# Kernel tuning notes

Hardware: AMD Instinct MI355X
Metric: run time of the kernel (lower is better)

## Reference

```python
import math
import jax, jax.numpy as jnp
from jax import lax

D_MODEL = 1024
BATCH = 32
SEQ = 2048
DEPTH = 2

GRID_W = 64
CTX_LEN = 256
MIX_W = D_MODEL
D_FF = 4 * D_MODEL
N_EVEN = (DEPTH + 1) // 2
N_ODD = DEPTH // 2
DEEPNORM_ALPHA = (2.0 * DEPTH) ** 0.25
DEEPNORM_BETA = (8.0 * DEPTH) ** -0.25
LN_EPS = 1e-5
N_MOD = 6

HY_W = MIX_W // 2
HY_SHORT = 3
HY_BANDS = 16
HY_PE_DIM = 2 * HY_BANDS + 1
HY_FFN = 64
HY_DECAY_MIN = -math.log(1e-2) / 1.5
HY_DECAY_MAX = -math.log(1e-2) / 0.3

HEAD_DIM = 64
SWA_HEADS = (MIX_W - HY_W) // HEAD_DIM
SWA_KV_HEADS = 2
SWA_GROUP = SWA_HEADS // SWA_KV_HEADS
WINDOW = 128
SWA_BLOCK = 128
ROPE_BASE = 10000.0

E_HY_COLS = 3 * HY_W
E_Q_COLS = SWA_HEADS * HEAD_DIM
E_KV_COLS = SWA_KV_HEADS * HEAD_DIM
E_IN_COLS = E_HY_COLS + E_Q_COLS + 2 * E_KV_COLS

RW_HEAD = 64
RW_W = MIX_W // 2
RW_HEADS = RW_W // RW_HEAD
RW_DECAY_LORA = 64
RW_AAA_LORA = 64
RW_GATE_LORA = 128
RW_GN_EPS = 64e-5
RW_COLS = 3 * RW_W + 2 * RW_DECAY_LORA + 2 * RW_AAA_LORA + RW_GATE_LORA

DN_HEAD = 128
DN_W = MIX_W - RW_W
DN_HEADS = DN_W // DN_HEAD
DN_SHORT = 3
DN_CHUNK = 64
DN_COLS = 4 * DN_W + 4 * DN_HEADS
O_IN_COLS = RW_COLS + DN_COLS


F32 = jnp.float32


def layer_norm(x, g, b):
    xf = x.astype(F32)
    mu = jnp.mean(xf, -1, keepdims=True)
    var = jnp.mean(jnp.square(xf - mu), -1, keepdims=True)
    return ((xf - mu) * lax.rsqrt(var + LN_EPS) * g + b).astype(x.dtype)


def l2_normalize(t, eps=1e-6):
    tf = t.astype(F32)
    return tf * lax.rsqrt(jnp.sum(tf * tf, -1, keepdims=True) + eps)


def centred_conv(u, w):
    width = w.shape[0]
    pad = width // 2
    L = u.shape[1]
    up = jnp.pad(u, ((0, 0), (pad, pad), (0, 0)))
    out = up[:, 0:L] * w[0]
    for j in range(1, width):
        out = out + up[:, j:j + L] * w[j]
    return out


def sq_relu_mlp(h, w1, w2):
    return jnp.square(jax.nn.relu(h @ w1)) @ w2


def hyena_filters(L, w1, b1, w2, b2, freq, w3, decay):
    t = jnp.arange(L, dtype=F32)
    t_norm = t / max(L - 1, 1)
    bands = jnp.linspace(1e-4, HY_BANDS - 1, HY_BANDS, dtype=F32)
    ang = 2.0 * math.pi * t[:, None] * bands[None, :] / L
    pe = jnp.concatenate([t_norm[:, None], jnp.cos(ang), -jnp.sin(ang)], axis=-1)
    h = jnp.sin(freq * (pe @ w1 + b1))
    h = jnp.sin(freq * (h @ w2 + b2))
    h = (h @ w3) * jnp.exp(-t_norm[:, None] * jnp.abs(decay))
    return h[:, :HY_W], h[:, HY_W:]


def bidir_long_conv(u, h_fwd, h_bwd, bias):
    L = u.shape[1]
    k = jnp.concatenate([h_fwd, jnp.zeros_like(h_fwd[:1]), h_bwd[:0:-1]], axis=0)
    uf = jnp.fft.rfft(u.astype(F32), n=2 * L, axis=1)
    kf = jnp.fft.rfft(k.astype(F32), n=2 * L, axis=0)
    y = jnp.fft.irfft(uf * kf[None], n=2 * L, axis=1)[:, :L]
    return (y + u.astype(F32) * bias).astype(u.dtype)


def hyena_mixer(p, conv_w, w1, b1, w2, b2, freq, w3, decay, bias):
    z = centred_conv(p, conv_w)
    x0, x1, v = jnp.split(z, 3, axis=-1)
    h_f, h_b = hyena_filters(p.shape[1], w1, b1, w2, b2, freq, w3, decay)
    return x0 * bidir_long_conv(x1 * v, h_f, h_b, bias)


def axial_rope(t):
    L = t.shape[1]
    pos = jnp.arange(L, dtype=jnp.int32)
    half = HEAD_DIM // 2
    quarter = half // 2
    inv_freq = ROPE_BASE ** (-jnp.arange(quarter, dtype=F32) / quarter)
    tf = t.astype(F32)

    def rot(u, p):
        ang = p.astype(F32)[:, None] * inv_freq[None, :]
        cos = jnp.cos(ang)[None, :, None, :]
        sin = jnp.sin(ang)[None, :, None, :]
        u1, u2 = u[..., :quarter], u[..., quarter:]
        return jnp.concatenate([u1 * cos - u2 * sin, u1 * sin + u2 * cos], axis=-1)

    out = jnp.concatenate([rot(tf[..., :half], pos // GRID_W), rot(tf[..., half:], pos % GRID_W)], axis=-1)
    return out.astype(t.dtype)


def sink_softmax(s, sink):
    sk = sink.astype(F32)[None, :, :, None, None]
    m = jnp.maximum(jnp.max(s, -1, keepdims=True), sk)
    p = jnp.exp(s - m)
    return p / (jnp.sum(p, -1, keepdims=True) + jnp.exp(sk - m))


def windowed_attention_latent(q, k, v, kc, vc, sink):
    bsz, L = q.shape[0], q.shape[1]
    n_blk = L // SWA_BLOCK
    span = SWA_BLOCK + 2 * WINDOW
    scale = HEAD_DIM ** -0.5
    kp = jnp.pad(k, ((0, 0), (WINDOW, WINDOW), (0, 0), (0, 0)))
    vp = jnp.pad(v, ((0, 0), (WINDOW, WINDOW), (0, 0), (0, 0)))

    def one_block(b):
        start = b * SWA_BLOCK
        qb = lax.dynamic_slice_in_dim(q, start, SWA_BLOCK, axis=1)
        kb = lax.dynamic_slice_in_dim(kp, start, span, axis=1)
        vb = lax.dynamic_slice_in_dim(vp, start, span, axis=1)
        qpos = start + jnp.arange(SWA_BLOCK)
        kpos = start - WINDOW + jnp.arange(span)
        ok = (jnp.abs(qpos[:, None] - kpos[None, :]) <= WINDOW) & (kpos[None, :] >= 0) & (kpos[None, :] < L)
        s_loc = jnp.einsum('bqhgd,bkhd->bhgqk', qb, kb).astype(F32) * scale
        s_loc = jnp.where(ok, s_loc, -jnp.inf)
        s_ctx = jnp.einsum('bqhgd,bchd->bhgqc', qb, kc).astype(F32) * scale
        p = sink_softmax(jnp.concatenate([s_loc, s_ctx], axis=-1), sink).astype(v.dtype)
        return (jnp.einsum('bhgqk,bkhd->bqhgd', p[..., :span], vb)
                + jnp.einsum('bhgqc,bchd->bqhgd', p[..., span:], vc))

    o = lax.map(one_block, jnp.arange(n_blk))
    return jnp.moveaxis(o, 0, 1).reshape(bsz, L, SWA_HEADS * HEAD_DIM)


def context_attention(qc, kc, vc, sink):
    bsz, Lc = qc.shape[0], qc.shape[1]
    s = jnp.einsum('bqhgd,bchd->bhgqc', qc, kc).astype(F32) * (HEAD_DIM ** -0.5)
    p = sink_softmax(s, sink).astype(vc.dtype)
    return jnp.einsum('bhgqc,bchd->bqhgd', p, vc).reshape(bsz, Lc, SWA_HEADS * HEAD_DIM)


def split_swa(p):
    bsz, L = p.shape[0], p.shape[1]
    o1 = E_HY_COLS
    o2 = o1 + E_Q_COLS
    o3 = o2 + E_KV_COLS
    q = p[..., o1:o2].reshape(bsz, L, SWA_HEADS, HEAD_DIM)
    k = p[..., o2:o3].reshape(bsz, L, SWA_KV_HEADS, HEAD_DIM)
    v = p[..., o3:].reshape(bsz, L, SWA_KV_HEADS, HEAD_DIM)
    return q, k, v


def even_mixer(h_lat, h_ctx, w_in, w_out, hy_conv, hy_w1, hy_b1, hy_w2, hy_b2, hy_freq, hy_w3,
               hy_decay, hy_bias, sink, ctx_out):
    bsz, L = h_lat.shape[0], h_lat.shape[1]
    Lc = h_ctx.shape[1]
    p_lat = h_lat @ w_in
    p_ctx = h_ctx @ w_in
    sink_g = sink.reshape(SWA_KV_HEADS, SWA_GROUP)
    q, k, v = split_swa(p_lat)
    qc, kc, vc = split_swa(p_ctx)
    q = axial_rope(q).reshape(bsz, L, SWA_KV_HEADS, SWA_GROUP, HEAD_DIM)
    k = axial_rope(k)
    y_a = hyena_mixer(p_lat[..., :E_HY_COLS], hy_conv, hy_w1, hy_b1, hy_w2, hy_b2, hy_freq, hy_w3,
                      hy_decay, hy_bias)
    y_b = windowed_attention_latent(q, k, v, kc, vc, sink_g)
    y_lat = jnp.concatenate([y_a, y_b], axis=-1) @ w_out
    if not ctx_out:
        return y_lat, None
    yc_a = hyena_mixer(p_ctx[..., :E_HY_COLS], hy_conv, hy_w1, hy_b1, hy_w2, hy_b2, hy_freq, hy_w3,
                       hy_decay, hy_bias)
    yc_b = context_attention(qc.reshape(bsz, Lc, SWA_KV_HEADS, SWA_GROUP, HEAD_DIM), kc, vc, sink_g)
    y_ctx = jnp.concatenate([yc_a, yc_b], axis=-1) @ w_out
    return y_lat, y_ctx


def _heads(t):
    return t.astype(F32).reshape(t.shape[0], t.shape[1], RW_HEADS, RW_HEAD)


def rwkv7_features(p, mu, w0, w2, a0, a2, g2, k_k, k_a):
    bsz, L = p.shape[0], p.shape[1]
    pp = jnp.pad(p, ((0, 0), (1, 1), (0, 0)))
    p = p + mu * (0.5 * (pp[:, :-2] + pp[:, 2:]) - p)
    o1, o2, o3 = RW_W, 2 * RW_W, 3 * RW_W
    o4 = o3 + 2 * RW_DECAY_LORA
    o5 = o4 + 2 * RW_AAA_LORA
    r, k, v = p[..., :o1], p[..., o1:o2], p[..., o2:o3]
    wd = p[..., o3:o4].reshape(bsz, L, 2, RW_DECAY_LORA)
    ad = p[..., o4:o5].reshape(bsz, L, 2, RW_AAA_LORA)
    gd = p[..., o5:]
    w_log = -jax.nn.softplus(-(w0 + jnp.einsum('bldr,drc->bldc', jnp.tanh(wd), w2))) - 0.5
    decay = jnp.exp(-jnp.exp(w_log.astype(F32)))
    a = jax.nn.sigmoid(a0 + jnp.einsum('bldr,drc->bldc', ad, a2))
    g = jax.nn.sigmoid(gd) @ g2
    kk = l2_normalize((k * k_k).reshape(bsz, L, RW_HEADS, RW_HEAD)).reshape(bsz, L, RW_W)
    k_dir = k[:, :, None] * (1.0 + (a - 1.0) * k_a)
    b_dir = kk[:, :, None] * a
    return r, v, g, kk, decay, k_dir, b_dir


def rwkv7_scan(r, decay, k, v, kk, b, s0, reverse):
    def step(S, inp):
        r_t, w_t, k_t, v_t, kk_t, b_t = inp
        sa = jnp.einsum('bhvk,bhk->bhv', S, kk_t)
        S = S * w_t[:, :, None, :] - sa[..., None] * b_t[:, :, None, :] + v_t[..., None] * k_t[:, :, None, :]
        return S, jnp.einsum('bhvk,bhk->bhv', S, r_t)

    xs = tuple(jnp.moveaxis(t, 1, 0) for t in (r, decay, k, v, kk, b))
    S, ys = lax.scan(step, s0, xs, reverse=reverse)
    return jnp.moveaxis(ys, 0, 1), S
# ... rest of the reference not shown
```

## Files before the change

### kernel.hip

```cpp
#include <hip/hip_runtime.h>
#include <hip/hip_cooperative_groups.h>
#include <cstdio>
#include <cstdint>
namespace cg = cooperative_groups;

typedef unsigned short u16;
typedef __attribute__((ext_vector_type(8))) short bf16x8;
typedef __attribute__((ext_vector_type(4))) float f32x4;
typedef __attribute__((ext_vector_type(16))) float f32x16;

#define DEV __device__ __forceinline__

constexpr int NLAT = 65536, NCTX = 8192, NTOK = 73728;
constexpr int PS0 = 2304;
constexpr int PS1 = 4096;
constexpr int DNO = 1920;
constexpr float ALPHA = 1.4142135623730951f;

constexpr size_t OFF_WIN0 = 0;
constexpr size_t OFF_WOUT0 = OFF_WIN0 + (size_t)2304 * 1024 * 2;
constexpr size_t OFF_W1_0 = OFF_WOUT0 + (size_t)1024 * 1024 * 2;
constexpr size_t OFF_W1_1 = OFF_W1_0 + (size_t)4096 * 1024 * 2;
constexpr size_t OFF_W2_0 = OFF_W1_1 + (size_t)4096 * 1024 * 2;
constexpr size_t OFF_W2_1 = OFF_W2_0 + (size_t)4096 * 1024 * 2;
constexpr size_t OFF_WIN1 = OFF_W2_1 + (size_t)4096 * 1024 * 2;
constexpr size_t OFF_WOUT1 = OFF_WIN1 + (size_t)4096 * 1024 * 2;
constexpr size_t OFF_MODV = OFF_WOUT1 + (size_t)1024 * 1024 * 2;
constexpr size_t OFF_KR2048 = OFF_MODV + (size_t)2 * 33 * 6144 * 4;
constexpr size_t OFF_KR256 = OFF_KR2048 + (size_t)512 * 4096 * 2;
constexpr size_t OFF_ROPE = OFF_KR256 + (size_t)512 * 512 * 2;
constexpr size_t OFF_BSUM = OFF_ROPE + 8192;
constexpr size_t OFF_G2T = OFF_BSUM + (size_t)65536 * 16 * 4;
constexpr size_t OFF_BAR = OFF_G2T + (size_t)512 * 128 * 2;
constexpr size_t OFF_X = (size_t)64 << 20;
constexpr size_t OFF_HY = OFF_X + (size_t)NTOK * 1024 * 2;
constexpr size_t OFF_BIG = OFF_HY + (size_t)NTOK * 1024 * 2;
constexpr size_t WS_NEED = OFF_BIG + (size_t)NTOK * 4096 * 2;
static_assert(OFF_BAR + 16384 <= OFF_X, "ws map");
constexpr size_t SO_U = 0;
constexpr size_t SO_X0 = SO_U + (size_t)512 * 32 * 2048 * 2;
constexpr size_t SO_UC = SO_X0 + (size_t)512 * 32 * 2048 * 2;
constexpr size_t SO_X0C = SO_UC + (size_t)512 * 32 * 256 * 2;

struct Params {
  const float *x, *c, *ctx, *c_ctx, *mod_w, *mod_b, *ln_g, *ln_b, *mlp_w1, *mlp_w2, *e_w_in, *e_w_out, *hy_conv,
      *hy_w1, *hy_b1, *hy_w2, *hy_b2, *hy_freq, *hy_w3, *hy_decay, *hy_bias, *attn_sink, *o_w_in, *o_w_out,
      *rw_mu, *rw_w0, *rw_w2, *rw_a0, *rw_a2, *rw_g2, *rw_kk, *rw_ka, *rw_rk, *rw_lnx_g, *rw_lnx_b,
      *dn_conv, *dn_A_log, *dn_dt_bias, *dn_norm_g;
  float* out;
  char* ws;
};

typedef float f32x2_t __attribute__((ext_vector_type(2)));
typedef __bf16 bf16x2_t __attribute__((ext_vector_type(2)));
DEV u16 f2bf(float f) { return __builtin_bit_cast(u16, (__bf16)f); }
DEV float bf2f(u16 h) { return __uint_as_float(((unsigned)h) << 16); }
DEV float bflo(unsigned u) { return __uint_as_float(u << 16); }
DEV float bfhi(unsigned u) { return __uint_as_float(u & 0xffff0000u); }
DEV unsigned pack2(float a, float b) { f32x2_t v = {a, b}; return __builtin_bit_cast(unsigned, __builtin_convertvector(v, bf16x2_t)); }
DEV void unpack8(const uint4& v, float* f) {
  f[0] = bflo(v.x); f[1] = bfhi(v.x); f[2] = bflo(v.y); f[3] = bfhi(v.y);
  f[4] = bflo(v.z); f[5] = bfhi(v.z); f[6] = bflo(v.w); f[7] = bfhi(v.w);
}
DEV uint4 pack8(const float* f) {
  uint4 v; v.x = pack2(f[0], f[1]); v.y = pack2(f[2], f[3]); v.z = pack2(f[4], f[5]); v.w = pack2(f[6], f[7]); return v;
}
DEV int modrow(int r) { return r < NLAT ? (r >> 11) : 32; }
DEV float sigm(float x) { return __builtin_amdgcn_rcpf(1.f + __expf(-x)); }
DEV float silu(float x) { return x * __builtin_amdgcn_rcpf(1.f + __expf(-x)); }
DEV float softplus(float x) { return fmaxf(x, 0.f) + __logf(1.f + __expf(-fabsf(x))); }
DEV float fast_tanh(float x) { return 1.f - 2.f * __builtin_amdgcn_rcpf(1.f + __expf(2.f * x)); }
DEV float wave_sum(float v) {
#pragma unroll
  for (int o = 32; o > 0; o >>= 1) v += __shfl_xor(v, o, 64);
  return v;
}

extern __shared__ __attribute__((aligned(16))) char dyn_smem[];
#define LAS __attribute__((address_space(3)))
constexpr int HALF_LDS = 65536;
constexpr int HS_OFF = 2 * HALF_LDS + 2048;
constexpr int LDS_BYTES = HS_OFF + 256;
#define VTID ((int)(threadIdx.x & 255))
#define VHALF ((int)__builtin_amdgcn_readfirstlane((int)(threadIdx.x >> 8)))
#define VBID ((int)(blockIdx.x * 2 + VHALF))
#define VNB ((int)(gridDim.x * 2))
DEV void hsync() {
  LAS unsigned* cnt = (LAS unsigned*)(dyn_smem + HS_OFF) + VHALF * 16;
  asm volatile("s_waitcnt vmcnt(0) lgkmcnt(0)" ::: "memory");
  unsigned tgt = 0u;
  if ((threadIdx.x & 63) == 0) {
    const unsigned old = __hip_atomic_fetch_add(cnt, 1u, __ATOMIC_RELAXED, __HIP_MEMORY_SCOPE_WORKGROUP);
    tgt = (old & ~3u) + 4u;
  }
  tgt = __builtin_amdgcn_readfirstlane(tgt);
  while (__hip_atomic_load(cnt, __ATOMIC_RELAXED, __HIP_MEMORY_SCOPE_WORKGROUP) < tgt) __builtin_amdgcn_s_sleep(0);
  asm volatile("s_waitcnt lgkmcnt(0)" ::: "memory");
}
#define HSYNC() hsync()

DEV void transpose_tile(const float* __restrict__ src, int K, int N, int Npad, u16* __restrict__ dst, int tile,
                               u16* sm) {
  const int tid = VTID;
  const int ntn = Npad >> 6;
  const int tk = tile / ntn, tn = tile - tk * ntn;
  const int n = tid & 63, kq = tid >> 6;
  const int gn = tn * 64 + n;
#pragma unroll 4
  for (int i = 0; i < 16; ++i) {
    int k = kq + 4 * i;
    float v = (gn < N) ? src[(size_t)(tk * 64 + k) * N + gn] : 0.f;
    sm[n * 66 + k] = f2bf(v);
  }
  HSYNC();
  const int n2 = tid >> 2, q = tid & 3;
  const unsigned* s32 = (const unsigned*)sm + (n2 * 66 + q * 16) / 2;
  uint4 a, b;
  a.x = s32[0]; a.y = s32[1]; a.z = s32[2]; a.w = s32[3];
  b.x = s32[4]; b.y = s32[5]; b.z = s32[6]; b.w = s32[7];
  u16* d = dst + (size_t)(tn * 64 + n2) * K + tk * 64 + q * 16;
  *(uint4*)d = a;
  *(uint4*)(d + 8) = b;
  HSYNC();
}

DEV void modv_item(const Params& p, int it, float* sl) {
  const int tid = VTID;
  const int l = it / 288, rem = it % 288, cc = rem / 3, rg = rem % 3;
  for (int idx = tid; idx < 11 * 1024; idx += 256) {
    int r = rg * 11 + (idx >> 10), k = idx & 1023;
    float cv = (r < 32) ? p.c[r * 1024 + k] : p.c_ctx[k];
    sl[idx] = cv / (1.f + expf(-cv));
  }
  HSYNC();
  const int cl = tid & 63, kg = tid >> 6;
  const int col = cc * 64 + cl;
  float acc[11];
#pragma unroll
  for (int r = 0; r < 11; ++r) acc[r] = 0.f;
  const float* w = p.mod_w + (size_t)l * 1024 * 6144 + (size_t)(kg * 256) * 6144 + col;
#pragma unroll 8
  for (int k = 0; k < 256; ++k) {
    float wv = w[(size_t)k * 6144];
#pragma unroll
    for (int r = 0; r < 11; ++r) acc[r] += sl[r * 1024 + kg * 256 + k] * wv;
  }
  HSYNC();
  float* red = sl;
#pragma unroll
  for (int r = 0; r < 11; ++r) red[(kg * 11 + r) * 64 + cl] = acc[r];
  HSYNC();
  for (int idx = tid; idx < 11 * 64; idx += 256) {
    int r = idx >> 6, c2 = idx & 63;
    float v = red[(0 * 11 + r) * 64 + c2] + red[(1 * 11 + r) * 64 + c2] + red[(2 * 11 + r) * 64 + c2] + red[(3 * 11 + r) * 64 + c2];
    int gcol = cc * 64 + c2;
    ((float*)(p.ws + OFF_MODV))[(size_t)(l * 33 + rg * 11 + r) * 6144 + gcol] = v + p.mod_b[l * 6144 + gcol];
  }
  HSYNC();
}

DEV void filter_item(const Params& p, int it, float* sm) {
  const int L = it < 2048 ? 2048 : 256;
  const int t = it < 2048 ? it : it - 2048;
  u16* R = (u16*)(p.ws + (L == 2048 ? OFF_KR2048 : OFF_KR256));
  float* pe = sm; float* h1 = sm + 64; float* h2 = sm + 128;
  const int tid = VTID;
  const float tn = (float)t / (float)(L - 1);
  if (tid < 33) {
    float v;
    if (tid == 0) v = tn;
    else {
      int i = (tid - 1) & 15;
      double band = 1e-4 + (double)i * ((15.0 - 1e-4) / 15.0);
      double ang = 2.0 * 3.14159265358979323846 * (double)t * band / (double)L;
      v = (tid <= 16) ? (float)cos(ang) : (float)(-sin(ang));
    }
    pe[tid] = v;
  }
  HSYNC();
  if (tid < 64) {
    float acc = p.hy_b1[tid];
#pragma unroll 11
    for (int i = 0; i < 33; ++i) acc += pe[i] * p.hy_w1[i * 64 + tid];
    h1[tid] = sinf(p.hy_freq[tid] * acc);
  }
  HSYNC();
  if (tid < 64) {
    float acc = p.hy_b2[tid];
#pragma unroll 16
    for (int i = 0; i < 64; ++i) acc += h1[i] * p.hy_w2[i * 64 + tid];
    h2[tid] = sinf(p.hy_freq[tid] * acc);
  }
  HSYNC();
#pragma unroll 1
  for (int q = 0; q < 4; ++q) {
    int o = tid + 256 * q;
    float acc = 0.f;
#pragma unroll 16
    for (int i = 0; i < 64; ++i) acc += h2[i] * p.hy_w3[i * 1024 + o];
    float val = acc * expf(-tn * fabsf(p.hy_decay[o]));
    if (o < 512) {
      if (t == 0) val += p.hy_bias[o];
      R[(size_t)o * 2 * L + L - t] = f2bf(val);
    } else {
      int c = o - 512;
      if (t >= 1) R[(size_t)c * 2 * L + L + t] = f2bf(val);
      else R[(size_t)c * 2 * L] = 0;
    }
  }
  HSYNC();
}

DEV void phase_prep(const Params& p, char* smem) {
  constexpr int T_IN0 = 16 * 36, T_OUT = 16 * 16, T_W = 16 * 64;
  constexpr int E0 = T_IN0, E1 = E0 + T_OUT, E2 = E1 + T_W, E3 = E2 + T_W, E4 = E3 + T_W, E5 = E4 + T_W,
                E6 = E5 + T_W, E7 = E6 + T_OUT, E8 = E7 + 576, E9 = E8 + 2304, E10 = E9 + 1, E11 = E10 + 16;
  for (int it = VBID; it < E11; it += VNB) {
    if (it >= E10) transpose_tile(p.rw_g2, 128, 512, 512, (u16*)(p.ws + OFF_G2T), it - E10, (u16*)smem);
    else if (it < E0) transpose_tile(p.e_w_in, 1024, 2304, 2304, (u16*)(p.ws + OFF_WIN0), it, (u16*)smem);
    else if (it < E1) transpose_tile(p.e_w_out, 1024, 1024, 1024, (u16*)(p.ws + OFF_WOUT0), it - E0, (u16*)smem);
    else if (it < E2) transpose_tile(p.mlp_w1, 1024, 4096, 4096, (u16*)(p.ws + OFF_W1_0), it - E1, (u16*)smem);
    else if (it < E3) transpose_tile(p.mlp_w1 + (size_t)1024 * 4096, 1024, 4096, 4096, (u16*)(p.ws + OFF_W1_1), it - E2, (u16*)smem);
    else if (it < E4) transpose_tile(p.mlp_w2, 4096, 1024, 1024, (u16*)(p.ws + OFF_W2_0), it - E3, (u16*)smem);
    else if (it < E5) transpose_tile(p.mlp_w2 + (size_t)1024 * 4096, 4096, 1024, 1024, (u16*)(p.ws + OFF_W2_1), it - E4, (u16*)smem);
    else if (it < E6) transpose_tile(p.o_w_in, 1024, 3984, 4096, (u16*)(p.ws + OFF_WIN1), it - E5, (u16*)smem);
    else if (it < E7) transpose_tile(p.o_w_out, 1024, 1024, 1024, (u16*)(p.ws + OFF_WOUT1), it - E6, (u16*)smem);
    else if (it < E8) modv_item(p, it - E7, (float*)smem);
    else if (it < E9) filter_item(p, it - E8, (float*)smem);
    else {
      float2* tab = (float2*)(p.ws + OFF_ROPE);
      for (int q = 0; q < 4; ++q) {
        int e = VTID * 4 + q;
        int pos = e >> 4, i = e & 15;
        float inv = powf(10000.f, -(float)i / 16.f);
        float ang = (float)pos * inv;
        tab[e] = make_float2(cosf(ang), sinf(ang));
      }
    }
  }
}

DEV void phase_init(const Params& p) {
// ... 185 lines not shown
DEV void ln_phase(const Params& p, int M, const float* __restrict__ g, const float* __restrict__ b,
                         const float* __restrict__ modl  , int shi, int sci) {
  u16* X = (u16*)(p.ws + OFF_X);
  u16* HM = (u16*)(p.ws + OFF_HY);
  const int lane = VTID & 63;
  const int gw = VBID * 4 + (VTID >> 6), nw = VNB * 4;
  uint4 nx0 = make_uint4(0u, 0u, 0u, 0u), nx1 = nx0;
  if (gw < M) {
    nx0 = *(const uint4*)(X + (size_t)gw * 1024 + lane * 8);
    nx1 = *(const uint4*)(X + (size_t)gw * 1024 + 512 + lane * 8);
  }
  for (int row = gw; row < M; row += nw) {
    u16* xr = X + (size_t)row * 1024;
    float f[16];
    unpack8(nx0, f);
    unpack8(nx1, f + 8);
    if (row + nw < M) {
      nx0 = *(const uint4*)(xr + (size_t)nw * 1024 + lane * 8);
      nx1 = *(const uint4*)(xr + (size_t)nw * 1024 + 512 + lane * 8);
    }
    float s = 0.f, q = 0.f;
#pragma unroll
    for (int j = 0; j < 16; ++j) { s += f[j]; q += f[j] * f[j]; }
#pragma unroll
    for (int o = 32; o > 0; o >>= 1) { s += __shfl_xor(s, o, 64); q += __shfl_xor(q, o, 64); }
    const float mu = s * (1.f / 1024.f);
    const float rs = rsqrtf(fmaxf(q * (1.f / 1024.f) - mu * mu, 0.f) + 1e-5f);
#pragma unroll
    for (int j = 0; j < 16; ++j) f[j] -= mu;
#pragma unroll
    for (int hh = 0; hh < 2; ++hh) {
      const int c0 = hh * 512 + lane * 8;
      float y[8];
#pragma unroll
      for (int j = 0; j < 8; ++j) y[j] = f[hh * 8 + j] * rs * g[c0 + j] + b[c0 + j];
      if (FINAL) {
        float* o = p.out + (size_t)row * 1024 + c0;
        *(float4*)o = make_float4(y[0], y[1], y[2], y[3]);
        *(float4*)(o + 4) = make_float4(y[4], y[5], y[6], y[7]);
      } else {
        *(uint4*)(xr + c0) = pack8(y);
        const float* m = modl + (size_t)modrow(row) * 6144;
        float h[8];
#pragma unroll
        for (int j = 0; j < 8; ++j) h[j] = y[j] * (1.f + m[sci * 1024 + c0 + j]) + m[shi * 1024 + c0 + j];
        *(uint4*)(HM + (size_t)row * 1024 + c0) = pack8(h);
      }
    }
  }
}

DEV void hyprep_item(const Params& p, int it, char* smem) {
  u16* su = (u16*)smem;
  u16* sx = su + 64 * 66;
  const u16* P = (const u16*)(p.ws + OFF_BIG);
  const int tid = VTID;
  const int ct = it & 7, st = it >> 3;
  int b, t0, L, rowbase;
  u16 *U, *X0;
  if (st < 1024) { b = st >> 5; t0 = (st & 31) * 64; L = 2048; rowbase = b * 2048;
    U = (u16*)((char*)p.out + SO_U); X0 = (u16*)((char*)p.out + SO_X0); }
  else { int s2 = st - 1024; b = s2 >> 2; t0 = (s2 & 3) * 64; L = 256; rowbase = NLAT + b * 256;
    U = (u16*)((char*)p.out + SO_UC); X0 = (u16*)((char*)p.out + SO_X0C); }
  const int c0 = ct * 64;
  {
    const int t = tid >> 2, cq = tid & 3;
    float z[3][16];
#pragma unroll
    for (int g = 0; g < 3; ++g)
#pragma unroll
      for (int j = 0; j < 16; ++j) z[g][j] = 0.f;
#pragma unroll
    for (int tap = 0; tap < 3; ++tap) {
      const int tt = t0 + t + tap - 1;
      if (tt >= 0 && tt < L) {
#pragma unroll
        for (int g = 0; g < 3; ++g) {
          const int col = g * 512 + c0 + cq * 16;
          const u16* src = P + (size_t)(rowbase + tt) * PS0 + col;
          float f[16];
          unpack8(*(const uint4*)src, f);
          unpack8(*(const uint4*)(src + 8), f + 8);
          const float* w = p.hy_conv + tap * 1536 + col;
#pragma unroll
          for (int j = 0; j < 16; ++j) z[g][j] += f[j] * w[j];
        }
      }
    }
#pragma unroll
    for (int j = 0; j < 16; ++j) {
      su[t * 66 + cq * 16 + j] = f2bf(z[1][j] * z[2][j]);
      sx[t * 66 + cq * 16 + j] = f2bf(z[0][j]);
    }
  }
  HSYNC();
  {
    const int c = tid >> 2, tq = tid & 3;
    unsigned wu[8], wx[8];
#pragma unroll
    for (int j = 0; j < 8; ++j) {
      wu[j] = (unsigned)su[(tq * 16 + 2 * j) * 66 + c] | ((unsigned)su[(tq * 16 + 2 * j + 1) * 66 + c] << 16);
      wx[j] = (unsigned)sx[(tq * 16 + 2 * j) * 66 + c] | ((unsigned)sx[(tq * 16 + 2 * j + 1) * 66 + c] << 16);
    }
    const size_t o = ((size_t)(c0 + c) * 32 + b) * L + t0 + tq * 16;
    *(uint4*)(U + o) = make_uint4(wu[0], wu[1], wu[2], wu[3]);
    *(uint4*)(U + o + 8) = make_uint4(wu[4], wu[5], wu[6], wu[7]);
    *(uint4*)(X0 + o) = make_uint4(wx[0], wx[1], wx[2], wx[3]);
    *(uint4*)(X0 + o + 8) = make_uint4(wx[4], wx[5], wx[6], wx[7]);
  }
  HSYNC();
}

DEV void rope_item(const Params& p, int it) {
  u16* P = (u16*)(p.ws + OFF_BIG);
  const float2* tab = (const float2*)(p.ws + OFF_ROPE);
  const int task = it * 256 + VTID;
  const int row = task / 40, rem = task - row * 40;
  const int head = rem >> 2, pr = rem & 3;
  const int d0 = (pr >> 1) * 32 + (pr & 1) * 8;
  const int t = row & 2047;
  const int posc = (pr >> 1) ? (t & 63) : (t >> 6);
  const int fi0 = (pr & 1) * 8;
  u16* ptr = P + (size_t)row * PS0 + 1536 + head * 64 + d0;
  float u1[8], u2[8], o1[8], o2[8];
  unpack8(*(const uint4*)ptr, u1);
  unpack8(*(const uint4*)(ptr + 16), u2);
#pragma unroll
  for (int j = 0; j < 8; ++j) {
    float2 cs = tab[posc * 16 + fi0 + j];
    o1[j] = u1[j] * cs.x - u2[j] * cs.y;
    o2[j] = u1[j] * cs.y + u2[j] * cs.x;
  }
  *(uint4*)ptr = pack8(o1);
  *(uint4*)(ptr + 16) = pack8(o2);
}

DEV void phase_hyprep_rope(const Params& p, char* smem) {
  constexpr int NH = 9216, NR = 10240;
  for (int it = VBID; it < NH + NR; it += VNB) {
    if (it < NH) hyprep_item(p, it, smem);
    else rope_item(p, it - NH);
  }
}

template <int L, int NT>
DEV void conv_item(const Params& p, int c, int th, char* smem) {
  const u16* R = (const u16*)(p.ws + (L == 2048 ? OFF_KR2048 : OFF_KR256)) + (size_t)c * 2 * L;
  const u16* U = (const u16*)((const char*)p.out + (L == 2048 ? SO_U : SO_UC));
  const u16* X0 = (const u16*)((const char*)p.out + (L == 2048 ? SO_X0 : SO_X0C));
  u16* Y = (u16*)(p.ws + OFF_HY);
  u16* Rs0 = (u16*)smem;
  u16* Rs1 = Rs0 + 2 * L + 8;
  const int tid = VTID, lane = tid & 63, wave = tid >> 6;
  for (int i = tid; i < 2 * L; i += 256) {
    Rs0[i] = R[i];
    Rs1[i] = (i + 1 < 2 * L) ? R[i + 1] : (u16)0;
  }
  HSYNC();
  const int r = lane & 31, h = lane >> 5;
  const char* lanebase = (r & 1) ? (const char*)Rs1 + 2 * (8 * h - r + L - 1) : (const char*)Rs0 + 2 * (8 * h - r + L);
  const int tw0 = th * 1024 + wave * NT * 32;
  f32x16 acc[NT];
#pragma unroll
  for (int i = 0; i < NT; ++i)
#pragma unroll
    for (int e = 0; e < 16; ++e) acc[i][e] = 0.f;
  u16* UC = Rs1 + 2 * L + 8;
  const u16* Ug = U + (size_t)c * 32 * L;
  const u16* ug0 = Ug + (size_t)(tid >> 5) * L + (tid & 31) * 8;
  u16* uc0 = UC + (tid >> 5) * 264 + (tid & 31) * 8;
  uint4 stg0 = *(const uint4*)(ug0), stg1 = *(const uint4*)(ug0 + (size_t)8 * L);
  uint4 stg2 = *(const uint4*)(ug0 + (size_t)16 * L), stg3 = *(const uint4*)(ug0 + (size_t)24 * L);
  for (int chk = 0; chk < L / 256; ++chk) {
    HSYNC();
    *(uint4*)(uc0) = stg0; *(uint4*)(uc0 + 8 * 264) = stg1; *(uint4*)(uc0 + 16 * 264) = stg2; *(uint4*)(uc0 + 24 * 264) = stg3;
    HSYNC();
    if (chk + 1 < L / 256) {
      const u16* un = ug0 + (chk + 1) * 256;
      stg0 = *(const uint4*)(un); stg1 = *(const uint4*)(un + (size_t)8 * L);
      stg2 = *(const uint4*)(un + (size_t)16 * L); stg3 = *(const uint4*)(un + (size_t)24 * L);
    }
#pragma unroll 4
    for (int s2 = 0; s2 < 16; ++s2) {
      const int st = chk * 16 + s2;
      bf16x8 bfrag = *(const bf16x8*)(UC + r * 264 + s2 * 16 + 8 * h);
#pragma unroll
      for (int i = 0; i < NT; ++i) {
        const unsigned* ap = (const unsigned*)(lanebase + 2 * (st * 16 - (tw0 + i * 32)));
        uint4 av = make_uint4(ap[0], ap[1], ap[2], ap[3]);
        acc[i] = __builtin_amdgcn_mfma_f32_32x32x16_bf16(*(bf16x8*)&av, bfrag, acc[i], 0, 0, 0);
      }
    }
  }
  const int rowbase = (L == 2048) ? r * 2048 : NLAT + r * 256;
#pragma unroll
  for (int i = 0; i < NT; ++i) {
#pragma unroll
    for (int g4 = 0; g4 < 4; ++g4) {
      const int tt = tw0 + i * 32 + 8 * g4 + 4 * h;
      uint2 xv = *(const uint2*)(X0 + ((size_t)c * 32 + r) * L + tt);
      float x0[4] = {bflo(xv.x), bfhi(xv.x), bflo(xv.y), bfhi(xv.y)};
#pragma unroll
      for (int e = 0; e < 4; ++e) Y[(size_t)(rowbase + tt + e) * 1024 + c] = f2bf(acc[i][g4 * 4 + e] * x0[e]);
    }
  }
  HSYNC();
}

DEV void attn_item(const Params& p, int b, int hq, int qb, bool isctx, char* smem) {
  const u16* P = (const u16*)(p.ws + OFF_BIG);
  u16* Y = (u16*)(p.ws + OFF_HY);
  u16* Ks = (u16*)smem;
  u16* Vt = Ks + 64 * 72;
  const int tid = VTID, lane = tid & 63, wave = tid >> 6;
  const int nq = lane & 15, quad = lane >> 4;
  const int qrow = (isctx ? NLAT + b * 256 : b * 2048) + qb * 64 + wave * 16 + nq;
  const int qpos = qb * 64 + wave * 16 + nq;
  const int hkv = hq >> 2;
  const int kcol = 2048 + hkv * 64, vcol = 2176 + hkv * 64;
  bf16x8 qf[2];
#pragma unroll
  for (int ks = 0; ks < 2; ++ks)
    qf[ks] = *(const bf16x8*)(P + (size_t)qrow * PS0 + 1536 + hq * 64 + ks * 32 + quad * 8);
  float m = p.attn_sink[hq];
  float lsum = (quad == 0) ? 1.f : 0.f;
  f32x4 oacc[4];
#pragma unroll
  for (int n = 0; n < 4; ++n) oacc[n] = (f32x4){0.f, 0.f, 0.f, 0.f};
  const int nloc = isctx ? 0 : 5;
  for (int ti = 0; ti < nloc + 4; ++ti) {
    int krow0, k0 = 0;
    bool masked;
    if (ti < nloc) {
      k0 = qb * 64 - 128 + ti * 64;
      if (k0 < 0 || k0 >= 2048) continue;
      krow0 = b * 2048 + k0; masked = true;
    } else { krow0 = NLAT + b * 256 + (ti - nloc) * 64; masked = false; }
    HSYNC();
    {
      const int key = tid >> 2, part = tid & 3;
      const u16* kp = P + (size_t)(krow0 + key) * PS0 + kcol + part * 16;
      const u16* vp = P + (size_t)(krow0 + key) * PS0 + vcol + part * 16;
      uint4 k0v = *(const uint4*)kp, k1v = *(const uint4*)(kp + 8);
      uint4 v0v = *(const uint4*)vp, v1v = *(const uint4*)(vp + 8);
      *(uint4*)(Ks + key * 72 + part * 16) = k0v;
      *(uint4*)(Ks + key * 72 + part * 16 + 8) = k1v;
      unsigned vw[8] = {v0v.x, v0v.y, v0v.z, v0v.w, v1v.x, v1v.y, v1v.z, v1v.w};
#pragma unroll
      for (int j = 0; j < 8; ++j) {
        Vt[(part * 16 + 2 * j) * 72 + key] = (u16)(vw[j] & 0xffffu);
        Vt[(part * 16 + 2 * j + 1) * 72 + key] = (u16)(vw[j] >> 16);
      }
    }
    HSYNC();
    f32x4 s[4];
#pragma unroll
    for (int n = 0; n < 4; ++n) {
      s[n] = (f32x4){0.f, 0.f, 0.f, 0.f};
#pragma unroll
      for (int ks = 0; ks < 2; ++ks) {
        bf16x8 kf = *(const bf16x8*)(Ks + (n * 16 + nq) * 72 + ks * 32 + quad * 8);
        s[n] = __builtin_amdgcn_mfma_f32_16x16x32_bf16(kf, qf[ks], s[n], 0, 0, 0);
      }
    }
    float mx = -1e30f;
#pragma unroll
    for (int n = 0; n < 4; ++n)
#pragma unroll
      for (int e = 0; e < 4; ++e) {
        float v = s[n][e] * 0.125f;
        if (masked) {
          int kpos = k0 + n * 16 + quad * 4 + e;
          int d = qpos - kpos;
          if (d > 128 || d < -128) v = -1e30f;
        }
        s[n][e] = v;
        mx = fmaxf(mx, v);
      }
    mx = fmaxf(mx, __shfl_xor(mx, 16, 64));
    mx = fmaxf(mx, __shfl_xor(mx, 32, 64));
    const float mn = fmaxf(m, mx);
    const float al = __expf(m - mn);
    m = mn;
    float ps = 0.f;
#pragma unroll
    for (int n = 0; n < 4; ++n)
#pragma unroll
      for (int e = 0; e < 4; ++e) { float pv = __expf(s[n][e] - mn); s[n][e] = pv; ps += pv; }
    lsum = lsum * al + ps;
#pragma unroll
    for (int n = 0; n < 4; ++n)
#pragma unroll
      for (int e = 0; e < 4; ++e) oacc[n][e] *= al;
#pragma unroll
    for (int hh = 0; hh < 2; ++hh) {
      uint4 pw;
      pw.x = pack2(s[2 * hh][0], s[2 * hh][1]); pw.y = pack2(s[2 * hh][2], s[2 * hh][3]);
      pw.z = pack2(s[2 * hh + 1][0], s[2 * hh + 1][1]); pw.w = pack2(s[2 * hh + 1][2], s[2 * hh + 1][3]);
      bf16x8 pb = *(bf16x8*)&pw;
#pragma unroll
      for (int n = 0; n < 4; ++n) {
        const u16* vr = Vt + (n * 16 + nq) * 72 + quad * 4;
        uint2 va = *(const uint2*)(vr + (2 * hh) * 16);
        uint2 vb = *(const uint2*)(vr + (2 * hh + 1) * 16);
        uint4 vv = make_uint4(va.x, va.y, vb.x, vb.y);
        oacc[n] = __builtin_amdgcn_mfma_f32_16x16x32_bf16(*(bf16x8*)&vv, pb, oacc[n], 0, 0, 0);
      }
    }
  }
  lsum += __shfl_xor(lsum, 16, 64);
  lsum += __shfl_xor(lsum, 32, 64);
  const float inv = 1.f / lsum;
  u16* yo = Y + (size_t)qrow * 1024 + 512 + hq * 64 + quad * 4;
#pragma unroll
  for (int n = 0; n < 4; ++n) {
    uint2 w;
    w.x = pack2(oacc[n][0] * inv, oacc[n][1] * inv);
    w.y = pack2(oacc[n][2] * inv, oacc[n][3] * inv);
    *(uint2*)(yo + n * 16) = w;
  }
  HSYNC();
}

DEV void phase_conv_attn(const Params& p, char* smem) {
  constexpr int N0 = 1024, N1 = N0 + 512, N2 = N1 + 8192, N3 = N2 + 1024;
#pragma unroll 1
  for (int it = VBID; it < N0; it += VNB) conv_item<2048, 8>(p, it >> 1, it & 1, smem);
  __builtin_amdgcn_sched_barrier(0);
#pragma unroll 1
  for (int it = VBID; it < N3; it += VNB) {
    if (it < N0) continue;
    if (it < N1) conv_item<256, 2>(p, it - N0, 0, smem);
  }
  __builtin_amdgcn_sched_barrier(0);
#pragma unroll 1
  for (int it = VBID; it < N3; it += VNB) {
    if (it < N1) continue;
    if (it < N2) { int a = it - N1; attn_item(p, a >> 8, (a >> 5) & 7, a & 31, false, smem); }
    else { int a = it - N2; attn_item(p, a >> 5, (a >> 2) & 7, a & 3, true, smem); }
  }
}

DEV void lds_wave_sync() {
  asm volatile("s_waitcnt lgkmcnt(0)" ::: "memory");
  __builtin_amdgcn_wave_barrier();
}

#define SCAN_SYNC() do { if (HW) __syncthreads(); else hsync(); } while (0)
template <bool HW>
DEV void rwkv_item(const Params& p, int ri, char* smem) {
  const u16* P = (const u16*)(p.ws + OFF_BIG);
  u16* O4 = (u16*)p.out;
  float* BS = (float*)(p.ws + OFF_BSUM);
  const int tid0 = VTID;
  const int wp0 = tid0 >> 7;
  const int cid = ri * 2 + wp0;
  const int b = cid >> 4, d = (cid >> 3) & 1, h = cid & 7;
  f32x4 S[4][2];
#pragma unroll
  for (int i = 0; i < 4; ++i)
#pragma unroll
    for (int j = 0; j < 2; ++j) S[i][j] = (f32x4){0.f, 0.f, 0.f, 0.f};
  uint4 bw[2][4];
  float l0[4];
  {
    const int lane = tid0 & 63, wi = (tid0 >> 6) & 1, fr = lane & 15, fq = lane >> 4;
    const float* wsrc = (wi == 0 ? p.rw_w2 : p.rw_a2) + (size_t)d * 64 * 512 + h * 64;
    const float* bsrc = (wi == 0 ? p.rw_w0 : p.rw_a0) + d * 512 + h * 64;
#pragma unroll
    for (int nt = 0; nt < 4; ++nt) {
      l0[nt] = bsrc[nt * 16 + fr];
#pragma unroll
      for (int ks = 0; ks < 2; ++ks) {
        __builtin_amdgcn_sched_barrier(0);
        float f[8];
        const float* wp_ = wsrc + (size_t)(ks * 32 + fq * 8) * 512 + nt * 16 + fr;
#pragma unroll
        for (int j = 0; j < 8; ++j) f[j] = wp_[j * 512];
        bw[ks][nt] = pack8(f);
      }
    }
  }
  uint4 pre[5][3];
#define RW_LOAD(CI)                                                                                 \
  {                                                                                                 \
    const int seg_ = (CI) < 16 ? 0 : 1;                                                             \
    const int ch_ = seg_ ? (CI)-16 : (CI);                                                          \
    const int Ls_ = seg_ ? 2048 : 256;                                                              \
    const int rb_ = seg_ ? b * 2048 : NLAT + b * 256;                                               \
    const int sidx_ = ch_ * 16 + stt;                                                               \
    const int t_ = d == 0 ? sidx_ : Ls_ - 1 - sidx_;                                                \
    const u16* prow_ = P + (size_t)(rb_ + t_) * PS1 + spart * 8;                                    \
    _Pragma("unroll") for (int g = 0; g < 5; ++g) {                                                 \
      const int col_ = g < 3 ? g * 512 + h * 64 : (g == 3 ? 1536 + d * 64 : 1664 + d * 64);         \
      _Pragma("unroll") for (int tap = 0; tap < 3; ++tap) {                                         \
        const int tt_ = t_ + tap - 1;                                                               \
        if (tt_ >= 0 && tt_ < Ls_) pre[g][tap] = *(const uint4*)(prow_ + (ptrdiff_t)(tap - 1) * PS1 + col_); \
        else pre[g][tap] = make_uint4(0u, 0u, 0u, 0u);                                              \
      }                                                                                             \
    }                                                                                               \
  }
  {
    const int pt = tid0 & 127, stt = pt >> 3, spart = pt & 7;
    RW_LOAD(0)
  }
  for (int cidx = 0; cidx < 144; ++cidx) {
    asm volatile("" ::: "memory");
// ... 781 lines not shown
```

Baseline: 7.535 ms.

## Prefetch next K/V tile in attention and relax hsync vmcnt wait

The sliding-window attention loop now issues the global loads for the next K/V tile into registers before computing on the current one, so load latency overlaps the MFMA work. The loop bounds are also precomputed to skip out-of-range tiles instead of testing them inside the loop. The half-block barrier no longer waits for outstanding global memory ops (vmcnt), only LDS ops, which is what lets the prefetch stay in flight across barriers. The conv filter staging now uses vectorized loads plus an LDS-to-LDS shifted copy, at the cost of one extra barrier. The risk is that any caller relying on hsync to drain global stores or loads now needs its own wait.

```diff
diff --git a/kernel.hip b/kernel.hip
--- a/kernel.hip
+++ b/kernel.hip
@@ -87,7 +87,7 @@
 #define VNB ((int)(gridDim.x * 2))
 DEV void hsync() {
   LAS unsigned* cnt = (LAS unsigned*)(dyn_smem + HS_OFF) + VHALF * 16;
-  asm volatile("s_waitcnt vmcnt(0) lgkmcnt(0)" ::: "memory");
+  asm volatile("s_waitcnt lgkmcnt(0)" ::: "memory");
   unsigned tgt = 0u;
   if ((threadIdx.x & 63) == 0) {
     const unsigned old = __hip_atomic_fetch_add(cnt, 1u, __ATOMIC_RELAXED, __HIP_MEMORY_SCOPE_WORKGROUP);
@@ -579,10 +579,9 @@
   u16* Rs0 = (u16*)smem;
   u16* Rs1 = Rs0 + 2 * L + 8;
   const int tid = VTID, lane = tid & 63, wave = tid >> 6;
-  for (int i = tid; i < 2 * L; i += 256) {
-    Rs0[i] = R[i];
-    Rs1[i] = (i + 1 < 2 * L) ? R[i + 1] : (u16)0;
-  }
+  for (int i = tid; i < (2 * L) / 8; i += 256) *(uint4*)(Rs0 + i * 8) = *(const uint4*)(R + i * 8);
+  HSYNC();
+  for (int i = tid; i < 2 * L; i += 256) Rs1[i] = (i + 1 < 2 * L) ? Rs0[i + 1] : (u16)0;
   HSYNC();
   const int r = lane & 31, h = lane >> 5;
   const char* lanebase = (r & 1) ? (const char*)Rs1 + 2 * (8 * h - r + L - 1) : (const char*)Rs0 + 2 * (8 * h - r + L);
@@ -654,22 +653,25 @@
   f32x4 oacc[4];
 #pragma unroll
   for (int n = 0; n < 4; ++n) oacc[n] = (f32x4){0.f, 0.f, 0.f, 0.f};
-  const int nloc = isctx ? 0 : 5;
-  for (int ti = 0; ti < nloc + 4; ++ti) {
-    int krow0, k0 = 0;
-    bool masked;
-    if (ti < nloc) {
-      k0 = qb * 64 - 128 + ti * 64;
-      if (k0 < 0 || k0 >= 2048) continue;
-      krow0 = b * 2048 + k0; masked = true;
-    } else { krow0 = NLAT + b * 256 + (ti - nloc) * 64; masked = false; }
+  const int lo = isctx ? 0 : (qb < 2 ? 2 - qb : 0);
+  const int hi = isctx ? 0 : (34 - qb < 5 ? 34 - qb : 5);
+  const int nl = hi - lo, ntile = nl + 4;
+  const int skey = tid >> 2, spart = tid & 3;
+  uint4 k0v, k1v, v0v, v1v;
+  {
+    const int kr = (nl > 0) ? b * 2048 + qb * 64 - 128 + lo * 64 : NLAT + b * 256;
+    const u16* kp = P + (size_t)(kr + skey) * PS0 + kcol + spart * 16;
+    const u16* vp = P + (size_t)(kr + skey) * PS0 + vcol + spart * 16;
+    k0v = *(const uint4*)kp; k1v = *(const uint4*)(kp + 8);
+    v0v = *(const uint4*)vp; v1v = *(const uint4*)(vp + 8);
+  }
+  for (int si = 0; si < ntile; ++si) {
+    int k0 = 0;
+    const bool masked = si < nl;
+    if (masked) k0 = qb * 64 - 128 + (lo + si) * 64;
     HSYNC();
     {
-      const int key = tid >> 2, part = tid & 3;
-      const u16* kp = P + (size_t)(krow0 + key) * PS0 + kcol + part * 16;
-      const u16* vp = P + (size_t)(krow0 + key) * PS0 + vcol + part * 16;
-      uint4 k0v = *(const uint4*)kp, k1v = *(const uint4*)(kp + 8);
-      uint4 v0v = *(const uint4*)vp, v1v = *(const uint4*)(vp + 8);
+      const int key = skey, part = spart;
       *(uint4*)(Ks + key * 72 + part * 16) = k0v;
       *(uint4*)(Ks + key * 72 + part * 16 + 8) = k1v;
       unsigned vw[8] = {v0v.x, v0v.y, v0v.z, v0v.w, v1v.x, v1v.y, v1v.z, v1v.w};
@@ -680,6 +682,14 @@
       }
     }
     HSYNC();
+    if (si + 1 < ntile) {
+      const int sn = si + 1;
+      const int kr = (sn < nl) ? b * 2048 + qb * 64 - 128 + (lo + sn) * 64 : NLAT + b * 256 + (sn - nl) * 64;
+      const u16* kp = P + (size_t)(kr + skey) * PS0 + kcol + spart * 16;
+      const u16* vp = P + (size_t)(kr + skey) * PS0 + vcol + spart * 16;
+      k0v = *(const uint4*)kp; k1v = *(const uint4*)(kp + 8);
+      v0v = *(const uint4*)vp; v1v = *(const uint4*)(vp + 8);
+    }
     f32x4 s[4];
 #pragma unroll
     for (int n = 0; n < 4; ++n) {
```

Result: no change. 7.465 ms (-0.9%).
